# Kernel optimization log

Measured on AMD Instinct MI355X. Metric: run time of the kernel, lower is better.

Reference implementation:

```python
"""One inference step of a 2-layer hybrid streaming encoder (parallel head groups, macaron SwiGLU).

Each layer does the following:
  x += 1/2 * SwiGLU(RMSNorm(x))
  h  = RMSNorm(x); z = h @ W_in, where W_in is a single combined projection with 3072 columns split among two head groups
    group A: chunk-band attention (8 heads x 64) with a learned clipped relative-position bias and QK-norm;
             each frame reads its own chunk of 64 frames plus the previous 8 chunks
    group B: differential attention (4 heads, q/k halves of 64, values of 128) with QK-norm, rotary and a learned lambda;
             chunk-causal over the whole past
  x += W_out @ concat(A_out, B_out)
  x += 1/2 * SwiGLU(RMSNorm(x))

Inputs:
  x_prompt  (BATCH, SEQ, D_MODEL)            first SEQ frames of new streams, positions 0..SEQ-1
  x_sample  (DEC_BATCH, DEC_SEQ, D_MODEL)    next frames of running streams, positions PAST_LEN..PAST_LEN+DEC_SEQ-1
  cache_a_k, cache_a_v (DEPTH, DEC_BATCH, min(8*CHUNK, PAST_LEN), 8, 64)   newest band rows of group A
  cache_b_k, cache_b_v (DEPTH, DEC_BATCH, PAST_LEN, 4, 128)                all past rows of group B (k = [k1|k2])

Returns the tuple
  (y_prompt  (BATCH, SEQ, D_MODEL),
   y_sample  (DEC_BATCH, DEC_SEQ, D_MODEL),
   new_a_k_prompt, new_a_v_prompt (DEPTH, BATCH, min(8*CHUNK, SEQ), 8, 64),
   new_b_k_prompt, new_b_v_prompt (DEPTH, BATCH, SEQ, 4, 128),
   new_a_k_sample, new_a_v_sample (DEPTH, DEC_BATCH, DEC_SEQ, 8, 64),
   new_b_k_sample, new_b_v_sample (DEPTH, DEC_BATCH, DEC_SEQ, 4, 128))
"""
import math
import jax, jax.numpy as jnp
from jax import lax

D_MODEL = 1024
BATCH = 16
SEQ = 2048
DEPTH = 2
DEC_BATCH = 32
DEC_SEQ = 64
PAST_LEN = 2048

CHUNK = 64
PREV_CHUNKS = 8
BAND_PREV = PREV_CHUNKS * CHUNK
BAND = BAND_PREV + CHUNK
MAX_REL = 128
N_REL = 2 * MAX_REL + 1
HA = 8
DA = 64
HB = 4
DB = 64
EB = 2 * DB
GROUP_W = HA * DA
MIX_W = 2 * GROUP_W
D_IN = 6 * GROUP_W
D_FF = 2816
Q_BLOCK = 128
ROPE_THETA = 10000.0
EPS = 1e-6
NEG = -1e30


def rms_norm(x, g):
    xf = x.astype(jnp.float32)
    y = xf * lax.rsqrt(jnp.mean(xf * xf, axis=-1, keepdims=True) + EPS)
    return (y * g.astype(jnp.float32)).astype(x.dtype)


def rope(x, pos):
    d = x.shape[-1]
    half = d // 2
    inv = ROPE_THETA ** (-jnp.arange(half, dtype=jnp.float32) * 2.0 / d)
    ang = pos.astype(jnp.float32)[:, None] * inv[None, :]
    cos = jnp.cos(ang)[:, None, :]
    sin = jnp.sin(ang)[:, None, :]
    xf = x.astype(jnp.float32)
    x1, x2 = xf[..., :half], xf[..., half:]
    return jnp.concatenate([x1 * cos - x2 * sin, x2 * cos + x1 * sin], axis=-1).astype(x.dtype)


def ffn_half(x, g, w_gate, w_up, w_down):
    h = rms_norm(x, g)
    a = jax.nn.silu(jnp.einsum('bsd,df->bsf', h, w_gate)) * jnp.einsum('bsd,df->bsf', h, w_up)
    return x + 0.5 * jnp.einsum('bsf,fd->bsd', a, w_down)


def project(h, w_in, g_qa, g_ka, g_qb, g_kb, pos):
    b, s, _ = h.shape
    z = jnp.einsum('bsd,de->bse', h, w_in)
    qa, ka, va, qb, kb, vb = jnp.split(z, 6, axis=-1)
    qa = rms_norm(qa.reshape(b, s, HA, DA), g_qa)
    ka = rms_norm(ka.reshape(b, s, HA, DA), g_ka)
    va = va.reshape(b, s, HA, DA)
    qb = rope(rms_norm(qb.reshape(b, s, 2 * HB, DB), g_qb), pos).reshape(b, s, HB, 2, DB)
    kb = rope(rms_norm(kb.reshape(b, s, 2 * HB, DB), g_kb), pos).reshape(b, s, HB, 2, DB)
    vb = vb.reshape(b, s, HB, EB)
    return qa, ka, va, qb, kb, vb


def rel_bias_lookup(table, qpos, kpos):
    idx = jnp.clip(qpos[:, None] - kpos[None, :], -MAX_REL, MAX_REL) + MAX_REL
    return table[:, idx]


def band_core(q, k, v, bias, valid):
    s = jnp.einsum('bqhd,bkhd->bhqk', q, k).astype(jnp.float32) * (DA ** -0.5)
    s = s + bias[None].astype(jnp.float32)
    s = jnp.where(valid[None, None, None, :], s, NEG)
    p = jax.nn.softmax(s, axis=-1).astype(v.dtype)
    return jnp.einsum('bhqk,bkhd->bqhd', p, v)


def band_attn_prompt(q, k, v, bias):
    b, s, h, d = q.shape
    nc = s // CHUNK
    pad = ((0, 0), (BAND_PREV, 0), (0, 0), (0, 0))
    kp = jnp.pad(k, pad)
    vp = jnp.pad(v, pad)
    qc = jnp.moveaxis(q.reshape(b, nc, CHUNK, h, d), 1, 0)
    rows = jnp.arange(BAND)

    def one_chunk(args):
        c, qch = args
        start = c * CHUNK
        kband = lax.dynamic_slice_in_dim(kp, start, BAND, axis=1)
        vband = lax.dynamic_slice_in_dim(vp, start, BAND, axis=1)
        valid = rows >= BAND_PREV - start
        return band_core(qch, kband, vband, bias, valid)

    out = lax.map(one_chunk, (jnp.arange(nc), qc))
    return jnp.moveaxis(out, 0, 1).reshape(b, s, h * d)


def diff_core(q, k, v, mask, lam):
    s = jnp.einsum('bqhmd,bkhmd->bhmqk', q, k).astype(jnp.float32) * (DB ** -0.5)
    s = jnp.where(mask[None, None, None], s, NEG)
    p = jax.nn.softmax(s, axis=-1)
    a = p[:, :, 0] - lam * p[:, :, 1]
    return jnp.einsum('bhqk,bkhe->bqhe', a.astype(v.dtype), v)


def diff_attn_prompt(q, k, v, lam):
    b, s = q.shape[0], q.shape[1]
    nb = s // Q_BLOCK
    qblk = jnp.moveaxis(q.reshape(b, nb, Q_BLOCK, HB, 2, DB), 1, 0)
    kchunk = jnp.arange(s) // CHUNK

    def one_block(args):
        i, qb = args
        qchunk = (i * Q_BLOCK + jnp.arange(Q_BLOCK)) // CHUNK
        mask = kchunk[None, :] <= qchunk[:, None]
        return diff_core(qb, k, v, mask, lam)

    out = lax.map(one_block, (jnp.arange(nb), qblk))
    return jnp.moveaxis(out, 0, 1).reshape(b, s, HB, EB)


def diff_post(o, g_sub, lam_init):
    b, s = o.shape[0], o.shape[1]
    return (rms_norm(o, g_sub) * (1.0 - lam_init)).reshape(b, s, HB * EB)


def out_proj(oa, ob, w_out):
    return jnp.einsum('bse,ed->bsd', jnp.concatenate([oa, ob], axis=-1), w_out)


def setup_inputs(seed: int = 0) -> dict:
    key = jax.random.key(seed)
    ks = jax.random.split(key, 32)
    f = jnp.float32
    nrm = lambda k, shape, scale: jax.random.normal(k, shape, f) * scale
    gain = lambda k, shape: 1.0 + 0.02 * jax.random.normal(k, shape, f)
    a_len = min(BAND_PREV, PAST_LEN)
    return {
        'x_prompt': nrm(ks[0], (BATCH, SEQ, D_MODEL), 1.0),
        'x_sample': nrm(ks[1], (DEC_BATCH, DEC_SEQ, D_MODEL), 1.0),
        'cache_a_k': nrm(ks[2], (DEPTH, DEC_BATCH, a_len, HA, DA), 1.0),
        'cache_a_v': nrm(ks[3], (DEPTH, DEC_BATCH, a_len, HA, DA), 1.0),
        'cache_b_k': nrm(ks[4], (DEPTH, DEC_BATCH, PAST_LEN, HB, EB), 1.0),
        'cache_b_v': nrm(ks[5], (DEPTH, DEC_BATCH, PAST_LEN, HB, EB), 1.0),
        'g_ffn1': gain(ks[6], (DEPTH, D_MODEL)),
        'w1_gate': nrm(ks[7], (DEPTH, D_MODEL, D_FF), D_MODEL ** -0.5),
        'w1_up': nrm(ks[8], (DEPTH, D_MODEL, D_FF), D_MODEL ** -0.5),
        'w1_down': nrm(ks[9], (DEPTH, D_FF, D_MODEL), D_FF ** -0.5),
        'g_mix': gain(ks[10], (DEPTH, D_MODEL)),
        'w_in': nrm(ks[11], (DEPTH, D_MODEL, D_IN), D_MODEL ** -0.5),
        'g_qa': gain(ks[12], (DEPTH, DA)),
        'g_ka': gain(ks[13], (DEPTH, DA)),
        'g_qb': gain(ks[14], (DEPTH, DB)),
        'g_kb': gain(ks[15], (DEPTH, DB)),
        'rel_bias': nrm(ks[16], (DEPTH, HA, N_REL), 0.1),
        'lam_q1': nrm(ks[17], (DEPTH, DB), 0.1),
        'lam_k1': nrm(ks[18], (DEPTH, DB), 0.1),
        'lam_q2': nrm(ks[19], (DEPTH, DB), 0.1),
        'lam_k2': nrm(ks[20], (DEPTH, DB), 0.1),
        'g_sub': gain(ks[21], (DEPTH, EB)),
        'w_out': nrm(ks[22], (DEPTH, MIX_W, D_MODEL), MIX_W ** -0.5),
        'g_ffn2': gain(ks[23], (DEPTH, D_MODEL)),
        'w2_gate': nrm(ks[24], (DEPTH, D_MODEL, D_FF), D_MODEL ** -0.5),
        'w2_up': nrm(ks[25], (DEPTH, D_MODEL, D_FF), D_MODEL ** -0.5),
        'w2_down': nrm(ks[26], (DEPTH, D_FF, D_MODEL), D_FF ** -0.5),
    }


def reference(x_prompt, x_sample, cache_a_k, cache_a_v, cache_b_k, cache_b_v,
              g_ffn1, w1_gate, w1_up, w1_down, g_mix, w_in, g_qa, g_ka, g_qb, g_kb,
              rel_bias, lam_q1, lam_k1, lam_q2, lam_k2, g_sub, w_out,
              g_ffn2, w2_gate, w2_up, w2_down):
    bp, s = x_prompt.shape[0], x_prompt.shape[1]
    bd, t = x_sample.shape[0], x_sample.shape[1]
    past = cache_b_k.shape[2]
    a_len = cache_a_k.shape[2]
    keep_p = min(BAND_PREV, s)

    pos_p = jnp.arange(s)
    pos_s = past + jnp.arange(t)
    band_q = BAND_PREV + jnp.arange(CHUNK)
    band_k = jnp.arange(BAND)
    kpos_a = jnp.concatenate([past - a_len + jnp.arange(a_len), pos_s])
    valid_s = jnp.ones((a_len + t,), dtype=bool)
    mask_s = jnp.ones((t, past + t), dtype=bool)

    yp, ys = x_prompt, x_sample
    pak, pav, pbk, pbv, sak, sav, sbk, sbv = [], [], [], [], [], [], [], []
    for l in range(DEPTH):
        lam_init = 0.8 - 0.6 * math.exp(-0.3 * l)
        lam = (jnp.exp(jnp.sum(lam_q1[l].astype(jnp.float32) * lam_k1[l].astype(jnp.float32)))
               - jnp.exp(jnp.sum(lam_q2[l].astype(jnp.float32) * lam_k2[l].astype(jnp.float32)))
               + lam_init)

        yp = ffn_half(yp, g_ffn1[l], w1_gate[l], w1_up[l], w1_down[l])
        qa, ka, va, qb, kb, vb = project(rms_norm(yp, g_mix[l]), w_in[l], g_qa[l], g_ka[l], g_qb[l], g_kb[l], pos_p)
        oa = band_attn_prompt(qa, ka, va, rel_bias_lookup(rel_bias[l], band_q, band_k))
        ob = diff_post(diff_attn_prompt(qb, kb, vb, lam), g_sub[l], lam_init)
        yp = yp + out_proj(oa, ob, w_out[l])
        yp = ffn_half(yp, g_ffn2[l], w2_gate[l], w2_up[l], w2_down[l])
        pak.append(ka[:, s - keep_p:])
        pav.append(va[:, s - keep_p:])
        pbk.append(kb.reshape(bp, s, HB, EB))
        pbv.append(vb)

        ys = ffn_half(ys, g_ffn1[l], w1_gate[l], w1_up[l], w1_down[l])
        qa, ka, va, qb, kb, vb = project(rms_norm(ys, g_mix[l]), w_in[l], g_qa[l], g_ka[l], g_qb[l], g_kb[l], pos_s)
        ka_all = jnp.concatenate([cache_a_k[l], ka], axis=1)
        va_all = jnp.concatenate([cache_a_v[l], va], axis=1)
        oa = band_core(qa, ka_all, va_all, rel_bias_lookup(rel_bias[l], pos_s, kpos_a), valid_s).reshape(bd, t, GROUP_W)
        kb_all = jnp.concatenate([cache_b_k[l].reshape(bd, past, HB, 2, DB), kb], axis=1)
        vb_all = jnp.concatenate([cache_b_v[l], vb], axis=1)
        ob = diff_post(diff_core(qb, kb_all, vb_all, mask_s, lam), g_sub[l], lam_init)
        ys = ys + out_proj(oa, ob, w_out[l])
        ys = ffn_half(ys, g_ffn2[l], w2_gate[l], w2_up[l], w2_down[l])
        sak.append(ka)
        sav.append(va)
        sbk.append(kb.reshape(bd, t, HB, EB))
        sbv.append(vb)

    return (yp, ys,
            jnp.stack(pak), jnp.stack(pav), jnp.stack(pbk), jnp.stack(pbv),
            jnp.stack(sak), jnp.stack(sav), jnp.stack(sbk), jnp.stack(sbv))
```

## Files before the change

### kernel.hip

```cpp
#include <hip/hip_runtime.h>
#include <hip/hip_cooperative_groups.h>
#include <cstdio>
#include <cstdint>
#include <cstddef>
namespace cg = cooperative_groups;
__device__ __forceinline__ int lane_id_fresh() { int l; asm volatile("v_mbcnt_lo_u32_b32 %0, -1, 0\n\tv_mbcnt_hi_u32_b32 %0, -1, %0" : "=v"(l)); return l; }
#ifndef PG8_PFD
#define PG8_PFD 4
#endif
namespace pg8 {
#define PG8_LAS __attribute__((address_space(3)))
typedef unsigned short bf16_t;
typedef short bf16x8 __attribute__((ext_vector_type(8)));
typedef float f32x4 __attribute__((ext_vector_type(4)));
typedef unsigned u32x4 __attribute__((ext_vector_type(4)));
constexpr int BM = 256, BK = 64, HALF = 128, HTB = HALF * BK * 2  , STAGE_BYTES = 8 * HTB, NXCD = 8, WGM = 8;

__host__ __device__ __forceinline__ int lds_byte(int r, int c) { const int st = (r >> 4) * 2 + (c >> 5), rr = r & 15, cc = c & 31, ob = rr * 64 + cc * 2; return st * 1024 + (ob ^ (((ob >> 9) & 1) << 5)); }
__host__ __device__ __forceinline__ void stage_rc(int b, int& R, int& C) { const int st = b / 1024, sb = b % 1024, swz = sb ^ (((sb >> 9) & 1) << 5); R = (st >> 1) * 16 + swz / 64; C = (st & 1) * 32 + (swz % 64) / 2; }
__host__ __device__ __forceinline__ int perm32(int rho) { const int n = rho >> 4, i = rho & 15; return 8 * (i >> 2) + 4 * n + (i & 3); }

struct Unit { int pm, pn, hm; };
struct Gemm { const bf16_t* A; const bf16_t* Bt; int M, N, K, ld; int blocked; };

// ... 406 lines not shown
}
__device__ __forceinline__ void xcd_barrier_complete(unsigned* bar, unsigned x, unsigned& nloc, unsigned& nx) {
    const unsigned G = gridDim.x * gridDim.y * gridDim.z;
    unsigned sum, cnt, mine, sp = 0u;
    for (;;) {
        sum = 0u; cnt = 0u; mine = 0u;
#pragma unroll
        for (unsigned j = 0; j < 16; ++j) { const unsigned c = xb_ld(&bar[XB_XCNT(j)]); sum += c; cnt += (c > 0u) ? 1u : 0u; mine = (j == x) ? c : mine; }
        if (sum == G) break;
        __builtin_amdgcn_s_sleep(1);
        if ((++sp & 255u) == 0u) { if (xb_ld(&bar[XB_TMO])) break; if (sp > XB_SPIN_CAP) { atomicAdd(&bar[XB_TMO], 1u); break; } }
    }
    nloc = mine > 0u ? mine : 1u; nx = cnt > 0u ? cnt : 1u;
}

__device__ __forceinline__ void xcd_barrier(const XcdBarrier& b) {
    asm volatile("s_waitcnt vmcnt(0)" ::: "memory");
    __syncthreads();
    if (threadIdx.x == 0) {
        unsigned* bar = b.bar;
        __builtin_amdgcn_s_waitcnt(0);
        unsigned nloc = b.st[0], nx = b.st[1];
        if (nloc == 0u) { xcd_barrier_complete(bar, b.x, nloc, nx); b.st[0] = nloc; b.st[1] = nx; }
        const unsigned old = xb_add(&bar[XB_XSUB(b.x)], 1u);
        const unsigned gen = old / nloc;
        if (old + 1u == (gen + 1u) * nloc) {
            __builtin_amdgcn_fence(__ATOMIC_RELEASE, "agent");
            asm volatile("s_waitcnt vmcnt(0)" ::: "memory");
            const unsigned og = xb_add(&bar[XB_TOP], 1u);
            const unsigned tg = og / nx;
            if (og + 1u == (tg + 1u) * nx) xb_add(&bar[XB_TOPGEN], 1u);
            else XB_SPIN(xb_ld(&bar[XB_TOPGEN]) == tg, bar);
            __builtin_amdgcn_fence(__ATOMIC_ACQUIRE, "agent");
            xb_add(&bar[XB_XGEN(b.x)], 1u);
            asm volatile("s_waitcnt vmcnt(0)" ::: "memory");
        } else {
            XB_SPIN(xb_ld(&bar[XB_XGEN(b.x)]) == gen, bar);
            __builtin_amdgcn_fence(__ATOMIC_ACQUIRE, "agent");
            asm volatile("s_waitcnt vmcnt(0)" ::: "memory");
        }
    }
    __syncthreads();
}
__device__ __forceinline__ int map_row(int kind, int n) {
    if (kind == 0) return n;
    if (kind == 1) return 256 * (n >> 7) + (n & 127);
    if (kind == 2) return 256 * (n >> 7) + 128 + (n & 127);
    const int sec = n >> 9, w = n & 511;
    if (sec == 2) return 2048 + w;
    if (sec == 5) return 2560 + w;
    const int qsec = sec == 0 ? 0 : sec == 1 ? 1 : sec == 3 ? 2 : 3;
    const int c = qsec * 512 + w, pn = c >> 8, ww = c & 255, hw = ww >> 6, d = ww & 63;
    return 256 * pn + 128 * (d >> 5) + 32 * hw + (d & 31);
}
__device__ __forceinline__ void transpose_item(const float* src, int ld_src, int k0, int n0, const float* gain, bf16_t* dst, size_t ld_dst, int kind, LAS float* scr, int lane) {
#pragma unroll 8
    for (int i = 0; i < 32; ++i) {
        const int kk = 2 * i + (lane >> 5);
        float v = src[(size_t)(k0 + kk) * ld_src + n0 + (lane & 31)];
        if (gain) v *= gain[k0 + kk];
        scr[kk * 33 + (lane & 31)] = v;
    }
    asm volatile("s_waitcnt lgkmcnt(0)" ::: "memory");
    const int c = lane & 7;
#pragma unroll
    for (int j = 0; j < 4; ++j) {
        const int n = (lane >> 3) + 8 * j; const LAS float* s = scr + (8 * c) * 33 + n;
        u32x4 o; o.x = cvt_pk_bf16(s[0 * 33], s[1 * 33]); o.y = cvt_pk_bf16(s[2 * 33], s[3 * 33]); o.z = cvt_pk_bf16(s[4 * 33], s[5 * 33]); o.w = cvt_pk_bf16(s[6 * 33], s[7 * 33]);
        if (kind == 4) { const int row = n0 + n; *(u32x4*)(dst + (((size_t)(row >> 8) * (DFF / 64) + (k0 >> 6)) * 256 + (row & 255)) * 64 + 8 * c) = o; }
        else *(u32x4*)(dst + (size_t)map_row(kind, n0 + n) * ld_dst + k0 + 8 * c) = o;
    }
    asm volatile("s_waitcnt lgkmcnt(0)" ::: "memory");
}
__device__ __forceinline__ void do_job(const float* src, int R, int C, const float* gain, bf16_t* dst, size_t ld_dst, int kind, int item, LAS float* scr, int lane) {
    const int nblk = C >> 5, kb = item / nblk, nb = item - kb * nblk;
    (void)R;
    transpose_item(src, C, 64 * kb, 32 * nb, gain, dst, ld_dst, kind, scr, lane);
}

__device__ __forceinline__ void convert_caches(KArgP A, LAS unsigned char* lds, int l, int gw, int NGW, int wave) {
    int lane_l = lane_id_fresh(); asm volatile("" : "+v"(lane_l)); const int lane = lane_l;
    unsigned char* ws = A->ws;
    LAS float* scr = (LAS float*)(lds + wave * 16384);
    constexpr int I_CAV = 32 * 128, I_CBV = 32 * 512;
    for (int it = gw; it < I_CAV + I_CBV; it += NGW) {
        if (it < I_CAV) {
            const int lb = l * 32 + (it >> 7), item = it & 127;
            do_job(A->in[3] + (size_t)lb * 512 * 512, 512, 512, nullptr, (bf16_t*)(ws + WS_VSA) + (size_t)lb * 512 * KSA_ROWS, KSA_ROWS, 0, item, scr, lane);
        } else {
            const int r = it - I_CAV, lb = l * 32 + (r >> 9), item = r & 511;
            do_job(A->in[5] + (size_t)lb * 2048 * 512, 2048, 512, nullptr, (bf16_t*)(ws + WS_VSB) + (size_t)lb * 512 * KSB_ROWS, KSB_ROWS, 0, item, scr, lane);
        }
    }
    for (int r = gw; r < 32 * 512 + 32 * 2048; r += NGW) {
        const float* s; bf16_t* d;
        if (r < 32 * 512) { const int lb = l * 32 + (r >> 9), key = r & 511; s = A->in[2] + ((size_t)lb * 512 + key) * 512; d = (bf16_t*)(ws + WS_KSA) + (size_t)(lb * KSA_ROWS + key) * 512; }
        else { const int q = r - 32 * 512, lb = l * 32 + (q >> 11), key = q & 2047; s = A->in[4] + ((size_t)lb * 2048 + key) * 512; d = (bf16_t*)(ws + WS_KSB) + (size_t)(lb * KSB_ROWS + key) * 512; }
        const f32x4 a = *(const f32x4*)(s + 8 * lane), b = *(const f32x4*)(s + 8 * lane + 4);
        u32x4 w; w.x = cvt_pk_bf16(a[0], a[1]); w.y = cvt_pk_bf16(a[2], a[3]); w.z = cvt_pk_bf16(b[0], b[1]); w.w = cvt_pk_bf16(b[2], b[3]);
        *(u32x4*)(d + 8 * lane) = w;
    }
}

__device__ __forceinline__ void prologue(KArgP A, LAS unsigned char* lds, int gw, int NGW, int wave) {
    int lane_l = lane_id_fresh(); asm volatile("" : "+v"(lane_l)); const int lane = lane_l;
    unsigned char* ws = A->ws;
    LAS float* scr = (LAS float*)(lds + wave * 16384);
    constexpr int I_GU = 16 * 88, I_D = 44 * 32, I_IN = 16 * 96, I_O = 16 * 32;
    constexpr int I_LAYER = 4 * I_GU + 2 * I_D + I_IN + I_O;
    constexpr int I_W = 2 * I_LAYER;
    for (int it = gw; it < I_W; it += NGW) {
        {
            const int l = it / I_LAYER; int r = it - l * I_LAYER;
            unsigned char* wl = ws + WS_W + (size_t)l * W_LAYER;
            const float* gf1 = A->in[6] + l * DM; const float* gmx = A->in[10] + l * DM; const float* gf2 = A->in[23] + l * DM;
            if (r < I_GU) { do_job(A->in[7] + (size_t)l * DM * DFF, DM, DFF, gf1, (bf16_t*)(wl + W_GU1), DM, 1, r, scr, lane); continue; } r -= I_GU;
            if (r < I_GU) { do_job(A->in[8] + (size_t)l * DM * DFF, DM, DFF, gf1, (bf16_t*)(wl + W_GU1), DM, 2, r, scr, lane); continue; } r -= I_GU;
            if (r < I_D)  { do_job(A->in[9] + (size_t)l * DM * DFF, DFF, DM, nullptr, (bf16_t*)(wl + W_D1), LDP, 4, r, scr, lane); continue; } r -= I_D;
            if (r < I_IN) { do_job(A->in[11] + (size_t)l * DM * 3072, DM, 3072, gmx, (bf16_t*)(wl + W_IN), DM, 3, r, scr, lane); continue; } r -= I_IN;
            if (r < I_O)  { do_job(A->in[22] + (size_t)l * DM * DM, DM, DM, nullptr, (bf16_t*)(wl + W_OUT), DM, 0, r, scr, lane); continue; } r -= I_O;
            if (r < I_GU) { do_job(A->in[24] + (size_t)l * DM * DFF, DM, DFF, gf2, (bf16_t*)(wl + W_GU2), DM, 1, r, scr, lane); continue; } r -= I_GU;
            if (r < I_GU) { do_job(A->in[25] + (size_t)l * DM * DFF, DM, DFF, gf2, (bf16_t*)(wl + W_GU2), DM, 2, r, scr, lane); continue; } r -= I_GU;
            do_job(A->in[26] + (size_t)l * DM * DFF, DFF, DM, nullptr, (bf16_t*)(wl + W_D2), LDP, 4, r, scr, lane);
        }
    }
    convert_caches(A, lds, 0, gw, NGW, wave);
    convert_caches(A, lds, 1, gw, NGW, wave);
    float* ssq = (float*)(ws + WS_SSQ);
    bf16_t* xb = (bf16_t*)(ws + WS_XB);
    for (int r = gw; r < MT; r += NGW) {
        const float* xr = (r < MP) ? A->in[0] + (size_t)r * DM : A->in[1] + (size_t)(r - MP) * DM;
        float s = 0.f;
#pragma unroll
        for (int j = 0; j < 4; ++j) {
            const f32x4 v = *(const f32x4*)(xr + 256 * j + 4 * lane);
            s += (v[0] * v[0] + v[1] * v[1]) + (v[2] * v[2] + v[3] * v[3]);
            u32x2 w; w.x = cvt_pk_bf16(v[0], v[1]); w.y = cvt_pk_bf16(v[2], v[3]);
            *(u32x2*)(xb + (size_t)r * DM + 256 * j + 4 * lane) = w;
        }
        s = wave_sum(s, lane);
        if (lane == 0) ssq[r] = s;
    }
    for (int i = gw * 64 + lane; i < 6 * MT; i += NGW * 64) ssq[MT + i] = 0.f;
    float* rope = (float*)(ws + WS_ROPE);
    for (int i = gw * 64 + lane; i < 2112 * 32; i += NGW * 64) {
        const int pos = i >> 5, j = i & 31;
        const double a = (double)((float)pos * (float)ROPE_INV[j]);
        const double kq = __builtin_rint(a * 0.63661977236758134308);
        const double rr = (a - kq * 1.5707963267948966192) - kq * 6.123233995736766e-17;
        const double r2 = rr * rr;
        const double sn = rr * (1.0 + r2 * (-1.0 / 6 + r2 * (1.0 / 120 + r2 * (-1.0 / 5040 + r2 * (1.0 / 362880 + r2 * (-1.0 / 39916800 + r2 * (1.0 / 6227020800.0)))))));
        const double cn = 1.0 + r2 * (-0.5 + r2 * (1.0 / 24 + r2 * (-1.0 / 720 + r2 * (1.0 / 40320 + r2 * (-1.0 / 3628800 + r2 * (1.0 / 479001600 + r2 * (-1.0 / 87178291200.0)))))));
        const int q = ((int)kq) & 3;
        const double c = q == 0 ? cn : q == 1 ? -sn : q == 2 ? -cn : sn;
        const double s = q == 0 ? sn : q == 1 ? cn : q == 2 ? -sn : -cn;
        rope[(size_t)pos * 64 + j] = (float)c; rope[(size_t)pos * 64 + 32 + j] = (float)s;
    }
    if (gw == 0) {
        unsigned* ctl = (unsigned*)(ws + WS_CTL);
        float* cst = (float*)(ws + WS_CTL + 4096);
        if (lane < 16) ctl[lane] = 0u;
        for (int i = lane; i < XCD_BAR_WORDS; i += 64) ((unsigned*)(ws + WS_BAR))[i] = 0u;
        for (int l = 0; l < 2; ++l) {
            const float mqa = wave_max(fabsf(A->in[12][l * 64 + lane]), lane), mka = wave_max(fabsf(A->in[13][l * 64 + lane]), lane);
            const float mqb = wave_max(fabsf(A->in[14][l * 64 + lane]), lane), mkb = wave_max(fabsf(A->in[15][l * 64 + lane]), lane);
            float mb = 0.f;
            for (int i = lane; i < 8 * 257; i += 64) mb = fmaxf(mb, fabsf(A->in[16][l * 8 * 257 + i]));
            mb = wave_max(mb, lane);
            const float d1 = wave_sum(A->in[17][l * 64 + lane] * A->in[18][l * 64 + lane], lane), d2 = wave_sum(A->in[19][l * 64 + lane] * A->in[20][l * 64 + lane], lane);
            const float lam_init = l == 0 ? 0.2f : 0.35550906759096934f;
            if (lane == 0) {
                cst[l * 8 + 0] = LOG2E * (8.0f * mqa * mka + mb);
                cst[l * 8 + 1] = LOG2E * (8.0f * mqb * mkb);
                cst[l * 8 + 2] = expf(d1) - expf(d2) + lam_init;
                cst[l * 8 + 3] = 1.0f - lam_init;
            }
        }
// ... 93 lines not shown
#pragma unroll
        for (int r = 0; r < 16; ++r) { o1[db][r] = 0.f; o2[db][r] = 0.f; }
    float l1 = 0.f, l2 = 0.f;
    const int key_l = 8 * wave + (lane & 7), c8 = lane >> 3;
    const bf16_t* kg = Kb + (size_t)key_l * 512 + 8 * c8;
    const int koff = ((key_l >> 5) * 8 + (c8 >> 1)) * 1024 + (swap23(key_l & 31) + 32 * (c8 & 1)) * 16;
    const int d_l = 16 * wave + (lane & 7);
    const bf16_t* vg = Vtb + (size_t)d_l * ldv + 8 * c8;
    const int voff = 16384 + (((c8 >> 2) * 4 + (d_l >> 5)) * 2 + ((c8 >> 1) & 1)) * 1024 + ((d_l & 31) + 32 * (c8 & 1)) * 16;
    u32x4 sk0 = *(const u32x4*)kg, sk1 = *(const u32x4*)(kg + 64), sv0 = *(const u32x4*)vg, sv1 = *(const u32x4*)(vg + (size_t)8 * ldv);
    *(LAS u32x4*)(lds + koff) = sk0; *(LAS u32x4*)(lds + koff + 4096) = sk1; *(LAS u32x4*)(lds + voff) = sv0; *(LAS u32x4*)(lds + voff + 128) = sv1;
    __syncthreads();
    for (int t = 0; t < T; ++t) {
        const bool more = t + 1 < T;
        if (more) {
            const bf16_t* kn = kg + (size_t)(t + 1) * 64 * 512; const bf16_t* vn = vg + (t + 1) * 64;
            sk0 = *(const u32x4*)kn; sk1 = *(const u32x4*)(kn + 64); sv0 = *(const u32x4*)vn; sv1 = *(const u32x4*)(vn + (size_t)8 * ldv);
        }
        if (t < tlim) {
            const LAS bf16x8* KF = (const LAS bf16x8*)(lds + (t & 1) * ATT_BUF);
            const LAS bf16x8* VF = KF + 1024;
#pragma unroll
            for (int j = 0; j < 2; ++j) {
                bf16x8 pa[2], pb[2];
                {
                    f32x16 sa;
#pragma unroll
                    for (int r = 0; r < 16; ++r) sa[r] = nshift;
#pragma unroll
                    for (int d0 = 0; d0 < 4; ++d0) sa = mfma32(KF[((j * 2 + 0) * 4 + d0) * 64 + lane], Qs[d0 * 64 + lane], sa);
                    float ps = 0.f;
#pragma unroll
                    for (int r = 0; r < 16; ++r) { sa[r] = fast_exp2(sa[r]); ps += sa[r]; }
                    l1 += ps; pa[0] = pack8(sa, 0); pa[1] = pack8(sa, 1);
                }
                {
                    f32x16 sa;
#pragma unroll
                    for (int r = 0; r < 16; ++r) sa[r] = nshift;
#pragma unroll
                    for (int d0 = 0; d0 < 4; ++d0) sa = mfma32(KF[((j * 2 + 1) * 4 + d0) * 64 + lane], Qs[(4 + d0) * 64 + lane], sa);
                    float ps = 0.f;
#pragma unroll
                    for (int r = 0; r < 16; ++r) { sa[r] = fast_exp2(sa[r]); ps += sa[r]; }
                    l2 += ps; pb[0] = pack8(sa, 0); pb[1] = pack8(sa, 1);
                }
#pragma unroll
                for (int db = 0; db < 4; ++db)
#pragma unroll
                    for (int s = 0; s < 2; ++s) {
                        const bf16x8 vf = VF[((j * 4 + db) * 2 + s) * 64 + lane];
                        o1[db] = mfma32(vf, pa[s], o1[db]); o2[db] = mfma32(vf, pb[s], o2[db]);
                    }
            }
        }
        if (more) {
            LAS unsigned char* nb = lds + ((t + 1) & 1) * ATT_BUF;
            *(LAS u32x4*)(nb + koff) = sk0; *(LAS u32x4*)(nb + koff + 4096) = sk1; *(LAS u32x4*)(nb + voff) = sv0; *(LAS u32x4*)(nb + voff + 128) = sv1;
        }
        __syncthreads();
    }
    if (tlim > 0) {
        const int le = lane_id_fresh(), r32e = le & 31, hie = le >> 5;
        l1 += shx(l1, le, 32); l2 += shx(l2, le, 32);
        const float i1 = 1.0f / l1, i2 = lam / l2;
        float ss = 0.f;
#pragma unroll
        for (int db = 0; db < 4; ++db)
#pragma unroll
            for (int r = 0; r < 16; ++r) { const float v = o1[db][r] * i1 - o2[db][r] * i2; o1[db][r] = v; ss += v * v; }
        ss += shx(ss, le, 32);
        const float rr = rsqrtf(ss * (1.0f / 128.0f) + EPS) * post;
#pragma unroll
        for (int db = 0; db < 4; ++db)
#pragma unroll
            for (int g = 0; g < 4; ++g) {
                const int d = 32 * db + 8 * g + 4 * hie;
                const f32x4 gs = *(const f32x4*)(gsub + d);
                u32x2 w; w.x = cvt_pk_bf16(o1[db][4 * g] * rr * gs[0], o1[db][4 * g + 1] * rr * gs[1]); w.y = cvt_pk_bf16(o1[db][4 * g + 2] * rr * gs[2], o1[db][4 * g + 3] * rr * gs[3]);
                *(u32x2*)(Outw + (size_t)r32e * DM + d) = w;
            }
    }
}
constexpr int U_BS = 128, U_BP = 512, U_AP = 1024, U_AS = 256, U_B = U_BS + U_BP, U_ALL = U_B + U_AP + U_AS;
__device__ __forceinline__ void attn_phase(KArgP A, int l, LAS unsigned char* lds, int wave, int cidx) {
    unsigned char* ws = A->ws;
    unsigned* ctr = (unsigned*)(ws + WS_CTL) + cidx;
    const float* cst = (const float*)(ws + WS_CTL + 4096) + l * 8;
    const float shA = cst[0], shB = cst[1], lam = cst[2], post = cst[3];
    volatile LAS int* bw = (volatile LAS int*)(lds + ATT_BW);
    const bf16_t* QA = (const bf16_t*)(ws + WS_QA); const bf16_t* QB = (const bf16_t*)(ws + WS_QB);
    bf16_t* O = (bf16_t*)(ws + WS_O);
    const float* bias = A->in[16] + (size_t)l * 8 * 257;
    const float* gsub = A->in[21] + l * 128;
    for (;;) {
        int lane_l = lane_id_fresh(); asm volatile("" : "+v"(lane_l)); const int lane = lane_l;
        __syncthreads();
        if (wave == 0 && lane == 0) bw[0] = (int)atomicAdd(ctr, 1u);
        __syncthreads();
        const int uid = __builtin_amdgcn_readfirstlane(bw[0]);
        if (uid >= U_ALL) break;
        if (uid < U_B) {
            int b, h, T, tlim, row0, ldv; const bf16_t* K; const bf16_t* Vt;
            if (uid < U_BS) { b = uid >> 2; h = uid & 3; T = 33; tlim = wave < 2 ? 33 : 0; row0 = MP + b * 64 + 32 * (wave & 1); ldv = KSB_ROWS;
                K = (const bf16_t*)(ws + WS_KSB) + (size_t)(l * 32 + b) * KSB_ROWS * 512 + h * 128;
                Vt = (const bf16_t*)(ws + WS_VSB) + ((size_t)(l * 32 + b) * 512 + h * 128) * KSB_ROWS; }
            else { const int v = uid - U_BS, qb = 7 - (v >> 6), w = v & 63; b = w >> 2; h = w & 3; T = 4 * qb + 4; tlim = 4 * qb + (wave >> 1) + 1; row0 = b * 2048 + 256 * qb + 32 * wave; ldv = 2048;
                K = (const bf16_t*)(ws + WS_KBP) + (size_t)b * 2048 * 512 + h * 128;
                Vt = (const bf16_t*)(ws + WS_VBP) + ((size_t)b * 512 + h * 128) * 2048; }
            attn_b_block(QB + (size_t)row0 * 512 + h * 128, K, Vt, ldv, T, tlim, -shB, lam, post, gsub, O + (size_t)row0 * DM + 512 + h * 128, lds, wave, lane);
        } else {
            int b, h, T, t_lo, t_hi, t_self, row0, ldv; const bf16_t* K; const bf16_t* Vt;
            if (uid < U_B + U_AP) { const int v = uid - U_B, cq = 7 - (v >> 7), w = v & 127; b = w >> 3; h = w & 7;
                const int kc0 = cq >= 2 ? 4 * cq - 8 : 0, cw = 4 * cq + (wave >> 1);
                T = 4 * cq + 4 - kc0; t_self = cw - kc0; t_hi = t_self; t_lo = cw - 8 - kc0 > 0 ? cw - 8 - kc0 : 0; row0 = b * 2048 + 256 * cq + 32 * wave; ldv = 2048;
                K = (const bf16_t*)(ws + WS_KAP) + ((size_t)b * 2048 + 64 * kc0) * 512 + h * 64;
                Vt = (const bf16_t*)(ws + WS_VAP) + ((size_t)b * 512 + h * 64) * 2048 + 64 * kc0; }
            else { const int v = uid - U_B - U_AP; b = v >> 3; h = v & 7; T = 9; t_self = 8; t_lo = wave < 2 ? 0 : 1; t_hi = wave < 2 ? 8 : 0; row0 = MP + b * 64 + 32 * (wave & 1); ldv = KSA_ROWS;
                K = (const bf16_t*)(ws + WS_KSA) + (size_t)(l * 32 + b) * KSA_ROWS * 512 + h * 64;
                Vt = (const bf16_t*)(ws + WS_VSA) + ((size_t)(l * 32 + b) * 512 + h * 64) * KSA_ROWS; }
            LAS float* E = (LAS float*)(lds + ATT_WAVE + wave * 8192);
#pragma unroll
            for (int j = 0; j < 5; ++j) { const int i = lane + 64 * j; int rel = i - 64; rel = rel < -128 ? -128 : (rel > 128 ? 128 : rel); E[i] = LOG2E * bias[h * 257 + rel + 128] - shA; }
            attn_a_block(QA + (size_t)row0 * 512 + h * 64, K, Vt, ldv, T, t_lo, t_hi, t_self, 32 * (wave & 1), O + (size_t)row0 * DM + h * 64, lds, wave, lane);
        }
    }
}

__device__ __forceinline__ bool in_phase(int p) { KArgP k = (KArgP)__builtin_amdgcn_kernarg_segment_ptr(); asm volatile("" : "+s"(k)); return k->ph_lo <= p && p < k->ph_hi; }
__global__ void __launch_bounds__(512, 2) mega_fwd(Args KA) {
    extern __shared__ __attribute__((aligned(16))) unsigned char lds_raw[];
    LAS unsigned char* lds = (LAS unsigned char*)lds_raw;
    const int tid = threadIdx.x, wave = __builtin_amdgcn_readfirstlane(tid >> 6);
    const int G = gridDim.x, bx = blockIdx.x;
    const int vcu = (G % 8 == 0) ? (bx % 8) * (G / 8) + bx / 8 : bx;
    (void)KA;
    if (tid == 0) { ((volatile LAS unsigned*)(lds + ATT_BW + 64))[0] = 0u; ((volatile LAS unsigned*)(lds + ATT_BW + 64))[1] = 0u; ((volatile LAS unsigned*)(lds + ATT_BW + 64))[2] = (unsigned)bx; }
    __syncthreads();
#define FRESH_KAP(name) KArgP name = (KArgP)__builtin_amdgcn_kernarg_segment_ptr(); asm volatile("" : "+s"(name))
#define IN_PH(p) in_phase(p)
#define SEAM(p) do { FRESH_KAP(ks_); if (ks_->coop && (p) + 1 < ks_->ph_hi) { XcdBarrier xb_; xb_.bar = (unsigned*)(ks_->ws + WS_BAR); xb_.x = xb_xcc_id(); xb_.st = (volatile LAS unsigned*)(lds + ATT_BW + 64); xcd_barrier(xb_); } } while (0)
#define KARGS() KArgP kap = (KArgP)__builtin_amdgcn_kernarg_segment_ptr(); asm volatile("" : "+s"(kap)); unsigned char* ws = kap->ws; float* out = kap->out; \
    float* ssq = (float*)(ws + WS_SSQ); bf16_t* xb = (bf16_t*)(ws + WS_XB); bf16_t* ab = (bf16_t*)(ws + WS_A); unsigned char* wl = ws + WS_W + (size_t)l * W_LAYER; (void)ssq; (void)xb; (void)ab; (void)wl; (void)out; \
    const int cx = __builtin_amdgcn_readfirstlane((int)((volatile LAS unsigned*)(lds + ATT_BW + 64))[2])
    if (IN_PH(0)) {
        KArgP kap = (KArgP)__builtin_amdgcn_kernarg_segment_ptr(); asm volatile("" : "+s"(kap));
        prologue(kap, lds, vcu * 8 + wave, G * 8, wave);
#ifdef PROBE_PRO2
        prologue(kap, lds, vcu * 8 + wave, G * 8, wave);
#endif
        { FRESH_KAP(ks_); if (ks_->coop && 1 < ks_->ph_hi) { cg::this_grid().sync();
            if (tid == 0) { unsigned* bar_ = (unsigned*)(ks_->ws + WS_BAR); const unsigned x_ = xb_xcc_id(); const unsigned r_ = xb_add(&bar_[XB_XCNT(x_)], 1u);
                if (G == 256 && r_ < 32u && x_ < 8u) ((volatile LAS unsigned*)(lds + ATT_BW + 64))[2] = r_ * 8u + x_; }
            __syncthreads(); } }
    }
#pragma unroll 1
    for (int l = 0; l < 2; ++l) {
        const int p0 = 1 + 7 * l;
        if (IN_PH(p0 + 0)) {
            KARGS();
            pg8::Gemm g{xb, (const bf16_t*)(wl + W_GU1), MT, 2 * DFF, DM, DM, 0};
            pg8::StaticOrder S; S.init(MT, 2 * DFF, G, cx);
            EpiSwiGLU E{ab, ssq + (size_t)(3 * l) * MT};
            pg8::gemm_phase<EpiSwiGLU, pg8::StaticOrder, true, true>(lds, g, S, E, wave);
#ifdef PROBE_UP2
            pg8::gemm_phase<EpiSwiGLU, pg8::StaticOrder, true, true>(lds, g, S, E, wave);
#endif
            SEAM(p0 + 0);
        }
        if (IN_PH(p0 + 1)) {
            KARGS();
            pg8::Gemm g{ab, (const bf16_t*)(wl + W_D1), MT, DM, DFF, LDP, 1};
            pg8::TailSplitOrder S; S.init(MT, DM, G, cx, 0, DOWN_WGM);
            EpiResid E{l == 0 ? kap->in[0] : out, l == 0 ? kap->in[1] : out + (size_t)MP * DM, out, xb, ssq + (size_t)(3 * l + 1) * MT, 0.5f};
            pg8::gemm_phase<EpiResid, pg8::TailSplitOrder, true, true>(lds, g, S, E, wave);
            SEAM(p0 + 1);
        }
        if (IN_PH(p0 + 2)) {
            {
                KARGS();
                pg8::Gemm g{xb, (const bf16_t*)(wl + W_IN), MT, 2048, DM, DM, 0};
                pg8::TailSplitOrder S; S.init(MT, 2048, G, cx);
                EpiQK E{ssq + (size_t)(3 * l + 1) * MT, ws, out, kap, l};
                pg8::gemm_phase<EpiQK, pg8::TailSplitOrder, true, true>(lds, g, S, E, wave);
#ifdef PROBE_QK2
// ... 87 lines not shown
```

Measured before the change: 4.384 ms.

## Fuse group-B sample cache fp32-to-bf16 conversion into attention producer waves

Stops pre-converting the group-B sample K/V caches to bf16 in a separate pass. A new attention block has two waves read the fp32 cache directly, convert it, and write the swizzled K and transposed V tiles into double-buffered LDS, while the other two waves run the differential attention MMA loop. This removes a full write-and-reread of the large cache workspace, but splits the block into producer and consumer waves, so only half the waves do compute for those units. It also moves the per-layer scalars into SGPRs with readfirstlane.

```diff
diff --git a/kernel.hip b/kernel.hip
--- a/kernel.hip
+++ b/kernel.hip
@@ -512,17 +512,14 @@
     int lane_l = lane_id_fresh(); asm volatile("" : "+v"(lane_l)); const int lane = lane_l;
     unsigned char* ws = A->ws;
     LAS float* scr = (LAS float*)(lds + wave * 16384);
-    constexpr int I_CAV = 32 * 128, I_CBV = 32 * 512;
-    for (int it = gw; it < I_CAV + I_CBV; it += NGW) {
-        if (it < I_CAV) {
+    constexpr int I_CAV = 32 * 128;
+    for (int it = gw; it < I_CAV; it += NGW) {
+        {
             const int lb = l * 32 + (it >> 7), item = it & 127;
             do_job(A->in[3] + (size_t)lb * 512 * 512, 512, 512, nullptr, (bf16_t*)(ws + WS_VSA) + (size_t)lb * 512 * KSA_ROWS, KSA_ROWS, 0, item, scr, lane);
-        } else {
-            const int r = it - I_CAV, lb = l * 32 + (r >> 9), item = r & 511;
-            do_job(A->in[5] + (size_t)lb * 2048 * 512, 2048, 512, nullptr, (bf16_t*)(ws + WS_VSB) + (size_t)lb * 512 * KSB_ROWS, KSB_ROWS, 0, item, scr, lane);
-        }
-    }
-    for (int r = gw; r < 32 * 512 + 32 * 2048; r += NGW) {
+        }
+    }
+    for (int r = gw; r < 32 * 512; r += NGW) {
         const float* s; bf16_t* d;
         if (r < 32 * 512) { const int lb = l * 32 + (r >> 9), key = r & 511; s = A->in[2] + ((size_t)lb * 512 + key) * 512; d = (bf16_t*)(ws + WS_KSA) + (size_t)(lb * KSA_ROWS + key) * 512; }
         else { const int q = r - 32 * 512, lb = l * 32 + (q >> 11), key = q & 2047; s = A->in[4] + ((size_t)lb * 2048 + key) * 512; d = (bf16_t*)(ws + WS_KSB) + (size_t)(lb * KSB_ROWS + key) * 512; }
@@ -782,12 +779,133 @@
             }
     }
 }
+__device__ __forceinline__ void attn_bs_block(KArgP A, int l, int b, int h, float nshift, float lam, float post, const float* gsub, LAS unsigned char* lds, int wave, int lane_in) {
+    int lane = lane_in; asm volatile("" : "+v"(lane));
+    unsigned char* ws = A->ws;
+    const int lb = l * 32 + b;
+    constexpr int T = 33;
+    const float* ck = A->in[4] + (size_t)lb * 2048 * 512 + h * 128;
+    const float* cv = A->in[5] + (size_t)lb * 2048 * 512 + h * 128;
+    const bf16_t* nk = (const bf16_t*)(ws + WS_KSB) + ((size_t)lb * KSB_ROWS + 2048) * 512 + h * 128;
+    const bf16_t* nv = (const bf16_t*)(ws + WS_VSB) + ((size_t)lb * 512 + h * 128) * KSB_ROWS + 2048;
+    const int li = (wave - 2) * 64 + lane;
+#define BS_FILL(t) do { \
+        LAS unsigned char* fb = lds + ((t) & 1) * ATT_BUF; \
+        if ((t) < 32) { \
+            _Pragma("unroll") for (int i = 0; i < 3; ++i) { const int ci = li + 384 * i; \
+                if (ci < 1024) { const int key = ci >> 4, c16 = ci & 15, c8 = c16 & 7; \
+                    const float* src = ck + (size_t)(64 * (t) + key) * 512 + 8 * c16; \
+                    const f32x4 a = *(const f32x4*)src, c = *(const f32x4*)(src + 4); \
+                    u32x4 w; w.x = cvt_pk_bf16(a[0], a[1]); w.y = cvt_pk_bf16(a[2], a[3]); w.z = cvt_pk_bf16(c[0], c[1]); w.w = cvt_pk_bf16(c[2], c[3]); \
+                    *(LAS u32x4*)(fb + ((key >> 5) * 8 + (c16 >> 3) * 4 + (c8 >> 1)) * 1024 + (swap23(key & 31) + 32 * (c8 & 1)) * 16) = w; } } \
+            if (li < 256) { const int g = li >> 5, d4 = li & 31; \
+                f32x4 r[8]; \
+                _Pragma("unroll") for (int kk = 0; kk < 8; ++kk) r[kk] = *(const f32x4*)(cv + (size_t)(64 * (t) + 8 * g + kk) * 512 + 4 * d4); \
+                _Pragma("unroll") for (int i = 0; i < 4; ++i) { const int d = 4 * d4 + i; \
+                    u32x4 w; w.x = cvt_pk_bf16(r[0][i], r[1][i]); w.y = cvt_pk_bf16(r[2][i], r[3][i]); w.z = cvt_pk_bf16(r[4][i], r[5][i]); w.w = cvt_pk_bf16(r[6][i], r[7][i]); \
+                    *(LAS u32x4*)(fb + 16384 + (((g >> 2) * 4 + (d >> 5)) * 2 + ((g >> 1) & 1)) * 1024 + ((d & 31) + 32 * (g & 1)) * 16) = w; } } \
+        } else { \
+            _Pragma("unroll") for (int i = 0; i < 3; ++i) { const int ci = li + 384 * i; \
+                if (ci < 1024) { const int key = ci >> 4, c16 = ci & 15, c8 = c16 & 7; \
+                    const u32x4 w = *(const u32x4*)(nk + (size_t)key * 512 + 8 * c16); \
+                    *(LAS u32x4*)(fb + ((key >> 5) * 8 + (c16 >> 3) * 4 + (c8 >> 1)) * 1024 + (swap23(key & 31) + 32 * (c8 & 1)) * 16) = w; \
+                    const int d = ci >> 3, g = ci & 7; \
+                    const u32x4 v = *(const u32x4*)(nv + (size_t)d * KSB_ROWS + 8 * g); \
+                    *(LAS u32x4*)(fb + 16384 + (((g >> 2) * 4 + (d >> 5)) * 2 + ((g >> 1) & 1)) * 1024 + ((d & 31) + 32 * (g & 1)) * 16) = v; } } \
+        } \
+    } while (0)
+    if (wave >= 2) {
+        BS_FILL(0);
+        __syncthreads();
+        for (int t = 0; t < T; ++t) {
+            if (t + 1 < T) BS_FILL(t + 1);
+            __syncthreads();
+        }
+    } else {
+        const int r32 = lane & 31, hi = lane >> 5;
+        const int row0 = MP + b * 64 + 32 * wave;
+        const bf16_t* Qw = (const bf16_t*)(ws + WS_QB) + (size_t)row0 * 512 + h * 128;
+        LAS bf16x8* Qs = (LAS bf16x8*)(lds + ATT_WAVE + wave * 8192);
+#pragma unroll
+        for (int m = 0; m < 2; ++m)
+#pragma unroll
+            for (int d0 = 0; d0 < 4; ++d0) Qs[(m * 4 + d0) * 64 + lane] = *(const bf16x8*)(Qw + (size_t)r32 * 512 + 64 * m + 16 * d0 + 8 * hi);
+        f32x16 o1[4], o2[4];
+#pragma unroll
+        for (int db = 0; db < 4; ++db)
+#pragma unroll
+            for (int r = 0; r < 16; ++r) { o1[db][r] = 0.f; o2[db][r] = 0.f; }
+        float l1 = 0.f, l2 = 0.f;
+        __syncthreads();
+        for (int t = 0; t < T; ++t) {
+            const LAS bf16x8* KF = (const LAS bf16x8*)(lds + (t & 1) * ATT_BUF);
+            const LAS bf16x8* VF = KF + 1024;
+#pragma unroll
+            for (int j = 0; j < 2; ++j) {
+                bf16x8 pa[2], pb[2];
+                {
+                    f32x16 sa;
+#pragma unroll
+                    for (int r = 0; r < 16; ++r) sa[r] = nshift;
+#pragma unroll
+                    for (int d0 = 0; d0 < 4; ++d0) sa = mfma32(KF[((j * 2 + 0) * 4 + d0) * 64 + lane], Qs[d0 * 64 + lane], sa);
+                    float ps = 0.f;
+#pragma unroll
+                    for (int r = 0; r < 16; ++r) { sa[r] = fast_exp2(sa[r]); ps += sa[r]; }
+                    l1 += ps; pa[0] = pack8(sa, 0); pa[1] = pack8(sa, 1);
+                }
+                {
+                    f32x16 sa;
+#pragma unroll
+                    for (int r = 0; r < 16; ++r) sa[r] = nshift;
+#pragma unroll
+                    for (int d0 = 0; d0 < 4; ++d0) sa = mfma32(KF[((j * 2 + 1) * 4 + d0) * 64 + lane], Qs[(4 + d0) * 64 + lane], sa);
+                    float ps = 0.f;
+#pragma unroll
+                    for (int r = 0; r < 16; ++r) { sa[r] = fast_exp2(sa[r]); ps += sa[r]; }
+                    l2 += ps; pb[0] = pack8(sa, 0); pb[1] = pack8(sa, 1);
+                }
+#pragma unroll
+                for (int db = 0; db < 4; ++db)
+#pragma unroll
+                    for (int s = 0; s < 2; ++s) {
+                        const bf16x8 vf = VF[((j * 4 + db) * 2 + s) * 64 + lane];
+                        o1[db] = mfma32(vf, pa[s], o1[db]); o2[db] = mfma32(vf, pb[s], o2[db]);
+                    }
+            }
+            __syncthreads();
+        }
+        const int le = lane_id_fresh(), r32e = le & 31, hie = le >> 5;
+        l1 += shx(l1, le, 32); l2 += shx(l2, le, 32);
+        const float i1 = 1.0f / l1, i2 = lam / l2;
+        float ss = 0.f;
+#pragma unroll
+        for (int db = 0; db < 4; ++db)
+#pragma unroll
+            for (int r = 0; r < 16; ++r) { const float v = o1[db][r] * i1 - o2[db][r] * i2; o1[db][r] = v; ss += v * v; }
+        ss += shx(ss, le, 32);
+        const float rr = rsqrtf(ss * (1.0f / 128.0f) + EPS) * post;
+        bf16_t* Outw = (bf16_t*)(ws + WS_O) + (size_t)row0 * DM + 512 + h * 128;
+#pragma unroll
+        for (int db = 0; db < 4; ++db)
+#pragma unroll
+            for (int g = 0; g < 4; ++g) {
+                const int d = 32 * db + 8 * g + 4 * hie;
+                const f32x4 gs = *(const f32x4*)(gsub + d);
+                u32x2 w; w.x = cvt_pk_bf16(o1[db][4 * g] * rr * gs[0], o1[db][4 * g + 1] * rr * gs[1]); w.y = cvt_pk_bf16(o1[db][4 * g + 2] * rr * gs[2], o1[db][4 * g + 3] * rr * gs[3]);
+                *(u32x2*)(Outw + (size_t)r32e * DM + d) = w;
+            }
+    }
+#undef BS_FILL
+}
 constexpr int U_BS = 128, U_BP = 512, U_AP = 1024, U_AS = 256, U_B = U_BS + U_BP, U_ALL = U_B + U_AP + U_AS;
 __device__ __forceinline__ void attn_phase(KArgP A, int l, LAS unsigned char* lds, int wave, int cidx) {
     unsigned char* ws = A->ws;
     unsigned* ctr = (unsigned*)(ws + WS_CTL) + cidx;
     const float* cst = (const float*)(ws + WS_CTL + 4096) + l * 8;
-    const float shA = cst[0], shB = cst[1], lam = cst[2], post = cst[3];
+#define SGPR_F(x) __builtin_bit_cast(float, __builtin_amdgcn_readfirstlane(__builtin_bit_cast(int, (x))))
+    const float shA = SGPR_F(cst[0]), shB = SGPR_F(cst[1]), lam = SGPR_F(cst[2]), post = SGPR_F(cst[3]);
+#undef SGPR_F
     volatile LAS int* bw = (volatile LAS int*)(lds + ATT_BW);
     const bf16_t* QA = (const bf16_t*)(ws + WS_QA); const bf16_t* QB = (const bf16_t*)(ws + WS_QB);
     bf16_t* O = (bf16_t*)(ws + WS_O);
@@ -800,7 +918,9 @@
         __syncthreads();
         const int uid = __builtin_amdgcn_readfirstlane(bw[0]);
         if (uid >= U_ALL) break;
-        if (uid < U_B) {
+        if (uid < U_BS) {
+            attn_bs_block(A, l, uid >> 2, uid & 3, -shB, lam, post, gsub, lds, wave, lane);
+        } else if (uid < U_B) {
             int b, h, T, tlim, row0, ldv; const bf16_t* K; const bf16_t* Vt;
             if (uid < U_BS) { b = uid >> 2; h = uid & 3; T = 33; tlim = wave < 2 ? 33 : 0; row0 = MP + b * 64 + 32 * (wave & 1); ldv = KSB_ROWS;
                 K = (const bf16_t*)(ws + WS_KSB) + (size_t)(l * 32 + b) * KSB_ROWS * 512 + h * 128;
```

After: 4.277 ms. 1.02x faster.
